# Kernel tuning notes

Hardware: AMD Instinct MI355X
Metric: run time of the kernel (lower is better)

## Reference

```python
"""Interleaved hybrid decoder trunk: RWKV-7 time mixing and DeepSeek-style sparse attention
(lightning indexer + top-k gathered MLA/MQA attention with a shared T5 relative bias), each
followed by a causal depthwise-conv gated FFN, with DeepNorm post-LayerNorm residuals.

Input  x: (BATCH, SEQ, D_MODEL) float32.
Output   : (BATCH, SEQ, D_MODEL).
Layer i uses mixer (i mod 2): even layers RWKV-7, odd layers DSA. All mixing is causal.
"""
import math
import jax, jax.numpy as jnp
from jax import lax

D_MODEL = 1024
BATCH = 32
SEQ = 2048
DEPTH = 4

N_MIXERS = 2
RWKV_HEAD = 64
RWKV_HEADS = D_MODEL // RWKV_HEAD
DECAY_LORA = 64
AAA_LORA = 64
MV_LORA = 32
GATE_LORA = 160
GN_EPS = 64e-5
N_RWKV_BRANCHES = 6
ATT_HEADS = 16
QK_HEAD = 64
V_HEAD = 64
Q_LORA = 256
KV_LORA = 128
IDX_HEADS = 8
IDX_DIM = 64
TOPK_MAX = 256
Q_BLOCK = 128
DSA_IN = Q_LORA + KV_LORA + IDX_DIM + IDX_HEADS
REL_BUCKETS = 32
REL_MAX_DIST = 128
D_FF = 2816
CONV_W = 3
DN_ALPHA = (2 * DEPTH) ** 0.25
DN_BETA = (8 * DEPTH) ** -0.25
LN_EPS = 1e-5


def layer_norm(x, g, b, eps=LN_EPS):
    xf = x.astype(jnp.float32)
    mu = xf.mean(-1, keepdims=True)
    var = jnp.square(xf - mu).mean(-1, keepdims=True)
    return ((xf - mu) * lax.rsqrt(var + eps) * g + b).astype(x.dtype)


def rms_norm(x, g, eps=1e-6):
    xf = x.astype(jnp.float32)
    return (xf * lax.rsqrt(jnp.square(xf).mean(-1, keepdims=True) + eps) * g).astype(x.dtype)


def token_shift(x):
    return jnp.pad(x, ((0, 0), (1, 0), (0, 0)))[:, :-1]


def t5_bucket(dist):
    n = jnp.maximum(dist, 0)
    max_exact = REL_BUCKETS // 2
    nf = jnp.maximum(n, 1).astype(jnp.float32)
    large = max_exact + (jnp.log(nf / max_exact) / math.log(REL_MAX_DIST / max_exact)
                         * (REL_BUCKETS - max_exact)).astype(jnp.int32)
    large = jnp.minimum(large, REL_BUCKETS - 1)
    return jnp.where(n < max_exact, n, large)


def _wkv7_step(state, inp):
    r_t, w_t, k_t, v_t, a_t, b_t = inp
    sa = jnp.einsum('bhvk,bhk->bhv', state, a_t)
    state = (state * w_t[:, :, None, :] + sa[..., None] * b_t[:, :, None, :]
             + v_t[..., None] * k_t[:, :, None, :])
    y = jnp.einsum('bhvk,bhk->bhv', state, r_t)
    return state, y


def rwkv7_time_mix(x, v_first, vres, mix, w_rkv, w0, w1, w2, a0, a1, a2, g1, g2,
                   k_k, k_a, r_k, lnx_g, lnx_b, w_o):
    B, S, D = x.shape
    H, N = RWKV_HEADS, RWKV_HEAD
    f32 = jnp.float32
    xx = token_shift(x) - x
    xm = x[None] + xx[None] * mix[:, None, None, :]
    r, k, v = jnp.einsum('nbsd,nde->nbse', xm[:3], w_rkv)
    xv, xw, xa, xg = xm[2], xm[3], xm[4], xm[5]
    w_log = -jax.nn.softplus(-(w0 + jnp.tanh(xw @ w1) @ w2)) - 0.5
    decay = jnp.exp(-jnp.exp(w_log.astype(f32)))
    if vres is None:
        v_first = v
    else:
        v0, v1, v2 = vres
        v = v + (v_first - v) * jax.nn.sigmoid(v0 + (xv @ v1) @ v2)
    a = jax.nn.sigmoid(a0 + (xa @ a1) @ a2)
    g = jax.nn.sigmoid(xg @ g1) @ g2
    heads = lambda t: t.reshape(B, S, H, N)
    kk = heads(k * k_k).astype(f32)
    kk = kk / jnp.maximum(jnp.sqrt(jnp.sum(kk * kk, -1, keepdims=True)), 1e-12)
    k = k * (1 + (a - 1) * k_a)
    rh, kh, vh, ah = heads(r), heads(k), heads(v), heads(a)
    tm = lambda t: jnp.moveaxis(t.astype(f32), 1, 0)
    xs = (tm(rh), tm(heads(decay)), tm(kh), tm(vh), tm(-kk), tm(kk * ah.astype(f32)))
    state0 = jnp.zeros((B, H, N, N), f32)
    _, y = lax.scan(_wkv7_step, state0, xs)
    y = jnp.moveaxis(y, 0, 1)
    mu = y.mean(-1, keepdims=True)
    var = jnp.square(y - mu).mean(-1, keepdims=True)
    y = ((y - mu) * lax.rsqrt(var + GN_EPS)).reshape(B, S, D) * lnx_g + lnx_b
    bonus = jnp.sum(rh * kh * r_k, -1, keepdims=True) * vh
    y = (y.astype(x.dtype) + bonus.reshape(B, S, D)) * g
    return y @ w_o, v_first


def dsa_attention(x, w_in, q_norm_g, kv_norm_g, w_uq, w_uk, w_uv, w_qidx, kidx_g, kidx_b,
                  rel_bias, w_o):
    B, S, D = x.shape
    H = ATT_HEADS
    topk = min(TOPK_MAX, S // 4)
    h = x @ w_in
    c_q, c_kv, k_idx, w_idx = jnp.split(
        h, [Q_LORA, Q_LORA + KV_LORA, Q_LORA + KV_LORA + IDX_DIM], axis=-1)
    c_q = rms_norm(c_q, q_norm_g)
    c_kv = rms_norm(c_kv, kv_norm_g)
    q = (c_q @ w_uq).reshape(B, S, H, QK_HEAD)
    q_idx = (c_q @ w_qidx).reshape(B, S, IDX_HEADS, IDX_DIM)
    k_idx = layer_norm(k_idx, kidx_g, kidx_b)
    w_idx = w_idx * (IDX_HEADS ** -0.5 * IDX_DIM ** -0.5)
    nb = S // Q_BLOCK
    blk = lambda t: jnp.swapaxes(t.reshape((B, nb, Q_BLOCK) + t.shape[2:]), 0, 1)
    starts = jnp.arange(nb, dtype=jnp.int32) * Q_BLOCK
    key_pos = jnp.arange(S, dtype=jnp.int32)
    qk_scale = QK_HEAD ** -0.5

    def block(args):
        q_b, qi_b, wi_b, t0 = args
        t_pos = t0 + jnp.arange(Q_BLOCK, dtype=jnp.int32)
        s_idx = jnp.einsum('bthd,bsd->bths', qi_b, k_idx)
        score = jnp.einsum('bths,bth->bts', jax.nn.relu(s_idx), wi_b).astype(jnp.float32)
        causal = key_pos[None, :] <= t_pos[:, None]
        score = jnp.where(causal[None], score, -jnp.inf)
        _, sel = lax.top_k(score, topk)
        kv_sel = jax.vmap(lambda c, i: c[i])(c_kv, sel)
        q_abs = jnp.einsum('bthd,hdc->bthc', q_b, w_uk)
        logits = jnp.einsum('bthc,btkc->bhtk', q_abs, kv_sel).astype(jnp.float32) * qk_scale
        dist = t_pos[None, :, None] - sel
        bias = rel_bias[t5_bucket(dist)].astype(jnp.float32)
        logits = logits + jnp.moveaxis(bias, -1, 1)
        logits = jnp.where((dist >= 0)[:, None], logits, -jnp.inf)
        p = jax.nn.softmax(logits, axis=-1).astype(x.dtype)
        o_lat = jnp.einsum('bhtk,btkc->bthc', p, kv_sel)
        o = jnp.einsum('bthc,hcv->bthv', o_lat, w_uv)
        return o.reshape(B, Q_BLOCK, H * V_HEAD)

    o = lax.map(block, (blk(q), blk(q_idx), blk(w_idx), starts))
    o = jnp.swapaxes(o, 0, 1).reshape(B, S, H * V_HEAD)
    return o @ w_o


def conv_ffn(x, w_up, conv_w, conv_b, w_down):
    S = x.shape[1]
    u = x @ w_up
    up = jnp.pad(u, ((0, 0), (CONV_W - 1, 0), (0, 0)))
    u = sum(up[:, j:j + S] * conv_w[j] for j in range(CONV_W)) + conv_b
    gate, val = jnp.split(u, 2, axis=-1)
    return (jax.nn.silu(gate) * val) @ w_down


def setup_inputs(seed: int = 0) -> dict:
    key = jax.random.key(seed)
    ks = iter(jax.random.split(key, 64))
    f32 = jnp.float32
    n = lambda shape, scale: scale * jax.random.normal(next(ks), shape, f32)
    D, H, N = D_MODEL, RWKV_HEADS, RWKV_HEAD
    n_rwkv = (DEPTH + 1) // 2
    n_dsa = DEPTH // 2
    n_vres = max(n_rwkv - 1, 0)
    return {
        "x": n((BATCH, SEQ, D), 1.0),
        "ln_g": 1.0 + n((DEPTH, 2, D), 0.02),
        "ln_b": n((DEPTH, 2, D), 0.02),
        "rwkv_mix": jax.random.uniform(next(ks), (n_rwkv, N_RWKV_BRANCHES, D), f32),
        "rwkv_w_rkv": n((n_rwkv, 3, D, D), D ** -0.5),
        "rwkv_w0": -1.5 + n((n_rwkv, D), 1.0),
        "rwkv_w1": n((n_rwkv, D, DECAY_LORA), D ** -0.5),
        "rwkv_w2": n((n_rwkv, DECAY_LORA, D), 0.5 * DECAY_LORA ** -0.5),
        "rwkv_a0": n((n_rwkv, D), 0.1),
        "rwkv_a1": n((n_rwkv, D, AAA_LORA), D ** -0.5),
        "rwkv_a2": n((n_rwkv, AAA_LORA, D), 0.5 * AAA_LORA ** -0.5),
        "rwkv_v0": n((n_vres, D), 0.1),
        "rwkv_v1": n((n_vres, D, MV_LORA), D ** -0.5),
        "rwkv_v2": n((n_vres, MV_LORA, D), 0.5 * MV_LORA ** -0.5),
        "rwkv_g1": n((n_rwkv, D, GATE_LORA), D ** -0.5),
        "rwkv_g2": n((n_rwkv, GATE_LORA, D), GATE_LORA ** -0.5),
        "rwkv_k_k": 0.85 + n((n_rwkv, D), 0.05),
        "rwkv_k_a": 1.0 + n((n_rwkv, D), 0.05),
        "rwkv_r_k": n((n_rwkv, H, N), 0.1),
        "rwkv_lnx_g": 1.0 + n((n_rwkv, D), 0.02),
        "rwkv_lnx_b": n((n_rwkv, D), 0.02),
        "rwkv_w_o": n((n_rwkv, D, D), DN_BETA * D ** -0.5),
        "dsa_w_in": n((n_dsa, D, DSA_IN), D ** -0.5),
        "dsa_q_norm_g": 1.0 + n((n_dsa, Q_LORA), 0.02),
        "dsa_kv_norm_g": 1.0 + n((n_dsa, KV_LORA), 0.02),
        "dsa_w_uq": n((n_dsa, Q_LORA, ATT_HEADS * QK_HEAD), Q_LORA ** -0.5),
        "dsa_w_uk": n((n_dsa, ATT_HEADS, QK_HEAD, KV_LORA), KV_LORA ** -0.5),
        "dsa_w_uv": n((n_dsa, ATT_HEADS, KV_LORA, V_HEAD), KV_LORA ** -0.5),
        "dsa_w_qidx": n((n_dsa, Q_LORA, IDX_HEADS * IDX_DIM), Q_LORA ** -0.5),
        "dsa_kidx_g": 1.0 + n((n_dsa, IDX_DIM), 0.02),
        "dsa_kidx_b": n((n_dsa, IDX_DIM), 0.02),
        "dsa_w_o": n((n_dsa, ATT_HEADS * V_HEAD, D), DN_BETA * (ATT_HEADS * V_HEAD) ** -0.5),
        "rel_bias": n((REL_BUCKETS, ATT_HEADS), 0.5),
        "ffn_w_up": n((DEPTH, D, 2 * D_FF), D ** -0.5),
        "ffn_conv_w": n((DEPTH, CONV_W, 2 * D_FF), CONV_W ** -0.5),
        "ffn_conv_b": n((DEPTH, 2 * D_FF), 0.02),
        "ffn_w_down": n((DEPTH, D_FF, D), DN_BETA * D_FF ** -0.5),
    }


def reference(x, ln_g, ln_b, rwkv_mix, rwkv_w_rkv, rwkv_w0, rwkv_w1, rwkv_w2, rwkv_a0, rwkv_a1,
              rwkv_a2, rwkv_v0, rwkv_v1, rwkv_v2, rwkv_g1, rwkv_g2, rwkv_k_k, rwkv_k_a, rwkv_r_k,
              rwkv_lnx_g, rwkv_lnx_b, rwkv_w_o, dsa_w_in, dsa_q_norm_g, dsa_kv_norm_g, dsa_w_uq,
              dsa_w_uk, dsa_w_uv, dsa_w_qidx, dsa_kidx_g, dsa_kidx_b, dsa_w_o, rel_bias,
              ffn_w_up, ffn_conv_w, ffn_conv_b, ffn_w_down):
    v_first = None
    for i in range(DEPTH):
        j = i // N_MIXERS
        if i % N_MIXERS == 0:
            vres = None if j == 0 else (rwkv_v0[j - 1], rwkv_v1[j - 1], rwkv_v2[j - 1])
            h, v_first = rwkv7_time_mix(
                x, v_first, vres, rwkv_mix[j], rwkv_w_rkv[j], rwkv_w0[j], rwkv_w1[j], rwkv_w2[j],
                rwkv_a0[j], rwkv_a1[j], rwkv_a2[j], rwkv_g1[j], rwkv_g2[j], rwkv_k_k[j],
                rwkv_k_a[j], rwkv_r_k[j], rwkv_lnx_g[j], rwkv_lnx_b[j], rwkv_w_o[j])
        else:
            h = dsa_attention(
                x, dsa_w_in[j], dsa_q_norm_g[j], dsa_kv_norm_g[j], dsa_w_uq[j], dsa_w_uk[j],
                dsa_w_uv[j], dsa_w_qidx[j], dsa_kidx_g[j], dsa_kidx_b[j], rel_bias, dsa_w_o[j])
        x = layer_norm(DN_ALPHA * x + h, ln_g[i, 0], ln_b[i, 0])
        f = conv_ffn(x, ffn_w_up[i], ffn_conv_w[i], ffn_conv_b[i], ffn_w_down[i])
        x = layer_norm(DN_ALPHA * x + f, ln_g[i, 1], ln_b[i, 1])
    return x
```

## Files before the change

### kernel.hip

```cpp
#include <hip/hip_runtime.h>
#include <hip/hip_cooperative_groups.h>
#include <cstdio>
namespace cg = cooperative_groups;

constexpr int EXTRA_SYNC = 0;
#ifndef SINGLE_LAUNCH
#define SINGLE_LAUNCH 1
#endif

#define LAS __attribute__((address_space(3)))
typedef _Float16 h16;
typedef _Float16 h16x8 __attribute__((ext_vector_type(8)));
typedef _Float16 h16x4 __attribute__((ext_vector_type(4)));
typedef _Float16 h16x2 __attribute__((ext_vector_type(2)));
typedef float f32x4 __attribute__((ext_vector_type(4)));
typedef float f32x2 __attribute__((ext_vector_type(2)));
typedef unsigned u32x4 __attribute__((ext_vector_type(4)));
typedef unsigned u32x2 __attribute__((ext_vector_type(2)));

constexpr int DM = 1024, SEQ = 2048, NBATCH = 32, MTOK = NBATCH * SEQ;
constexpr int DFF = 2816;
constexpr size_t MiB = (size_t)1 << 20;
constexpr float DN_ALPHA = 1.6817928305074290f;
constexpr int LDS_BYTES = 147456;
// ... 408 lines not shown
            __syncthreads();
#pragma unroll
            for (int i = 0; i < 8; ++i) {
                const int n = i * 8 + (tid >> 6), k = tid & 63, nn = n0 + n;
                if (nn < J.N) J.dst[(size_t)nn * J.ldd + k0 + k] = (h16)tile[k * 65 + n];
            }
            __syncthreads();
        }
    }
}

__device__ __forceinline__ void wave_sum4(float (&v)[4]) {
#pragma unroll
    for (int o = 32; o > 0; o >>= 1) {
        float t[4];
#pragma unroll
        for (int k = 0; k < 4; ++k) t[k] = __shfl_xor(v[k], o);
#pragma unroll
        for (int k = 0; k < 4; ++k) v[k] += t[k];
    }
}
__device__ __forceinline__ void ln_phase(const Params& p, const float* g, const float* b, bool final_out) {
    const int tid = opaque_tid();
    const int lane = tid & 63, wave = tid >> 6;
    float* tb = p.out;
    h16* x16 = (h16*)(p.ws + OFF_X16);
    f32x4 gg[4], bb[4];
#pragma unroll
    for (int i = 0; i < 4; ++i) { gg[i] = *(const f32x4*)(g + i * 256 + lane * 4); bb[i] = *(const f32x4*)(b + i * 256 + lane * 4); }
    for (int rowb = (blockIdx.x * 8 + wave) * 4; rowb < MTOK; rowb += gridDim.x * 32) {
        f32x4 v[4][4];
        float s[4];
#pragma unroll
        for (int k = 0; k < 4; ++k) {
            s[k] = 0.f;
            if (final_out) {
                const float* rp = tb + (size_t)(rowb + k) * 1024;
#pragma unroll
                for (int i = 0; i < 4; ++i) v[k][i] = *(const f32x4*)(rp + i * 256 + lane * 4);
            } else {
                const h16* hp = (const h16*)tb + (size_t)(rowb + k) * 1024;
#pragma unroll
                for (int i = 0; i < 4; ++i) { const h16x4 hv = *(const h16x4*)(hp + i * 256 + lane * 4); v[k][i] = (f32x4){(float)hv[0], (float)hv[1], (float)hv[2], (float)hv[3]}; }
            }
#pragma unroll
            for (int i = 0; i < 4; ++i) s[k] += (v[k][i][0] + v[k][i][1]) + (v[k][i][2] + v[k][i][3]);
        }
        wave_sum4(s);
        float q[4];
#pragma unroll
        for (int k = 0; k < 4; ++k) {
            s[k] *= (1.0f / 1024.0f); q[k] = 0.f;
#pragma unroll
            for (int i = 0; i < 4; ++i)
#pragma unroll
                for (int jj = 0; jj < 4; ++jj) { const float d = v[k][i][jj] - s[k]; q[k] += d * d; }
        }
        wave_sum4(q);
#pragma unroll
        for (int k = 0; k < 4; ++k) {
            const float rstd = rsqrtf(q[k] * (1.0f / 1024.0f) + 1e-5f);
            const int row = rowb + k;
#pragma unroll
            for (int i = 0; i < 4; ++i) {
                f32x4 y;
#pragma unroll
                for (int jj = 0; jj < 4; ++jj) y[jj] = (v[k][i][jj] - s[k]) * rstd * gg[i][jj] + bb[i][jj];
                if (final_out) *(f32x4*)(tb + (size_t)row * 1024 + i * 256 + lane * 4) = y;
                else { u32x2 w; w.x = pk2(y[0], y[1]); w.y = pk2(y[2], y[3]); *(u32x2*)(x16 + xrow(row) * 1024 + i * 256 + lane * 4) = w; }
            }
        }
    }
}

__device__ __forceinline__ void conv_phase(const Params& p, int layer) {
    const h16* u = (const h16*)(p.ws + F_U16);
    h16* act = (h16*)(p.ws + F_ACT);
    const float* cw = p.in[34] + (size_t)layer * 3 * 5632;
    const float* cb = p.in[35] + (size_t)layer * 5632;
    const size_t gtid = (size_t)blockIdx.x * 512 + opaque_tid(), nth = (size_t)gridDim.x * 512;
    const size_t ntask = (size_t)2048 * 352;
    for (size_t task = gtid; task < ntask; task += nth) {
        const int cgp = (int)(task % 352), rc = (int)(task / 352), f = cgp * 8, r0 = rc * 16;
        float wg[3][8], wv[3][8], bg[8], bv[8];
#pragma unroll
        for (int jj = 0; jj < 3; ++jj)
#pragma unroll
            for (int hlf = 0; hlf < 2; ++hlf) {
                const f32x4 a = *(const f32x4*)(cw + jj * 5632 + f + hlf * 4), c = *(const f32x4*)(cw + jj * 5632 + DFF + f + hlf * 4);
#pragma unroll
                for (int e = 0; e < 4; ++e) { wg[jj][hlf * 4 + e] = a[e]; wv[jj][hlf * 4 + e] = c[e]; }
            }
#pragma unroll
        for (int hlf = 0; hlf < 2; ++hlf) {
            const f32x4 a = *(const f32x4*)(cb + f + hlf * 4), c = *(const f32x4*)(cb + DFF + f + hlf * 4);
#pragma unroll
            for (int e = 0; e < 4; ++e) { bg[hlf * 4 + e] = a[e]; bv[hlf * 4 + e] = c[e]; }
        }
        float g2[8], g1[8], v2[8], v1[8];
#pragma unroll
        for (int e = 0; e < 8; ++e) { g2[e] = 0.f; g1[e] = 0.f; v2[e] = 0.f; v1[e] = 0.f; }
        if ((r0 & 2047) != 0) {
            unpack8(*(const u32x4*)(u + (size_t)(r0 - 2) * 5632 + f), g2); unpack8(*(const u32x4*)(u + (size_t)(r0 - 1) * 5632 + f), g1);
            unpack8(*(const u32x4*)(u + (size_t)(r0 - 2) * 5632 + DFF + f), v2); unpack8(*(const u32x4*)(u + (size_t)(r0 - 1) * 5632 + DFF + f), v1);
        }
#pragma unroll 1
        for (int i0 = 0; i0 < 16; i0 += 4) {
            u32x4 lg[4], lv[4];
#pragma unroll
            for (int i = 0; i < 4; ++i) { const size_t ro = (size_t)(r0 + i0 + i) * 5632; lg[i] = *(const u32x4*)(u + ro + f); lv[i] = *(const u32x4*)(u + ro + DFF + f); }
#pragma unroll
            for (int i = 0; i < 4; ++i) {
                float g0[8], v0[8], o[8];
                unpack8(lg[i], g0); unpack8(lv[i], v0);
#pragma unroll
                for (int e = 0; e < 8; ++e) {
                    const float G = wg[0][e] * g2[e] + wg[1][e] * g1[e] + wg[2][e] * g0[e] + bg[e];
                    const float V = wv[0][e] * v2[e] + wv[1][e] * v1[e] + wv[2][e] * v0[e] + bv[e];
                    o[e] = G * sigmoidf_(G) * V;
                    g2[e] = g1[e]; g1[e] = g0[e]; v2[e] = v1[e]; v1[e] = v0[e];
                }
                *(u32x4*)(act + (size_t)(r0 + i0 + i) * DFF + f) = pack8((f32x4){o[0], o[1], o[2], o[3]}, (f32x4){o[4], o[5], o[6], o[7]});
            }
        }
    }
}

__device__ __forceinline__ void mix_phase(const Params& p, int j) {
    const h16* x16 = (const h16*)(p.ws + OFF_X16);
    h16* xr = (h16*)p.out; h16* xk = (h16*)p.out + (size_t)MTOK * 1024; h16* xv = (h16*)(p.ws + R_G16);
    const float* mix = p.in[3] + j * 6 * 1024;
    const size_t gtid = (size_t)blockIdx.x * 512 + opaque_tid(), nth = (size_t)gridDim.x * 512;
    for (size_t idx = gtid; idx < (size_t)MTOK * 128; idx += nth) {
        const int row = (int)(idx >> 7), c8 = (int)(idx & 127) * 8;
        const h16* xp = x16 + xrow(row) * 1024 + c8;
        float xc[8], xq[8];
        unpack8(*(const u32x4*)xp, xc); unpack8(*(const u32x4*)(xp - 1024), xq);
#pragma unroll
        for (int e = 0; e < 8; ++e) xq[e] -= xc[e];
        const size_t o = (size_t)row * 1024 + c8;
#pragma unroll
        for (int bsel = 0; bsel < 3; ++bsel) {
            const f32x4 m0 = *(const f32x4*)(mix + bsel * 1024 + c8), m1 = *(const f32x4*)(mix + bsel * 1024 + c8 + 4);
            f32x4 a, b;
#pragma unroll
            for (int e = 0; e < 4; ++e) { a[e] = xc[e] + xq[e] * m0[e]; b[e] = xc[4 + e] + xq[4 + e] * m1[e]; }
            h16* dst = bsel == 0 ? xr : (bsel == 1 ? xk : xv);
            *(u32x4*)(dst + o) = pack8(a, b);
        }
    }
}

__device__ __forceinline__ float dppf(float x, const int ctrl_sel) {
    const int v = __builtin_bit_cast(int, x);
    int r;
    if (ctrl_sel == 0) r = __builtin_amdgcn_update_dpp(0, v, 0xB1, 0xF, 0xF, true);
    else if (ctrl_sel == 1) r = __builtin_amdgcn_update_dpp(0, v, 0x4E, 0xF, 0xF, true);
    else if (ctrl_sel == 2) r = __builtin_amdgcn_update_dpp(0, v, 0x141, 0xF, 0xF, true);
    else r = __builtin_amdgcn_update_dpp(0, v, 0x140, 0xF, 0xF, true);
    return __builtin_bit_cast(float, r);
}
__device__ __forceinline__ float red4(float x) { x += dppf(x, 0); x += dppf(x, 1); return x; }
__device__ __forceinline__ float red16(float x) { x += dppf(x, 0); x += dppf(x, 1); x += dppf(x, 2); x += dppf(x, 3); return x; }
__device__ __forceinline__ void unpack4(u32x2 w, float* f) {
    h16x4 h = __builtin_bit_cast(h16x4, w);
#pragma unroll
    for (int i = 0; i < 4; ++i) f[i] = (float)h[i];
}
constexpr int SCAN_BUF = 8256;
__device__ __forceinline__ void scan_phase(const Params& p, int j, unsigned char* smem) {
    const int tid = opaque_tid();
    const int wave = tid >> 6, lane = tid & 63, slot = wave >> 2, w4 = wave & 3;
    float* LB = (float*)smem + slot * (2 * SCAN_BUF);
    const h16* r16 = (const h16*)(p.ws + R_R16);
    const h16* k16 = (const h16*)(p.ws + R_K16);
    const h16* v16 = (j == 0) ? (const h16*)(p.ws + OFF_VF) : (const h16*)(p.ws + R_V16);
    const h16* g16 = (const h16*)(p.ws + R_G16);
    const h16* e16 = (const h16*)p.out;
    const h16* a16 = (const h16*)p.out + (size_t)MTOK * 1024;
    h16* y16 = (h16*)(p.ws + (j == 0 ? R_V16 : OFF_VF));
    const int tp = w4 * 4 + (lane >> 4), k4 = (lane & 15) * 4;
    const int vrow = w4 * 16 + (lane >> 2), kq = lane & 3;
    for (int pair = blockIdx.x; pair < 256; pair += gridDim.x) {
        const int chain = pair * 2 + slot, b = chain >> 4, h = chain & 15;
        const int col = h * 64 + k4;
        const f32x4 c_kk = *(const f32x4*)(p.in[16] + j * 1024 + col), c_ka = *(const f32x4*)(p.in[17] + j * 1024 + col), c_rk = *(const f32x4*)(p.in[18] + j * 1024 + col);
        const f32x4 c_lg = *(const f32x4*)(p.in[19] + j * 1024 + col), c_lb = *(const f32x4*)(p.in[20] + j * 1024 + col);
        f32x2 S[8];
#pragma unroll
        for (int i = 0; i < 8; ++i) S[i] = (f32x2){0.f, 0.f};
        u32x2 pr[6];
        {
            const size_t go = ((size_t)(b * 2048 + tp)) * 1024 + col;
            pr[0] = *(const u32x2*)(r16 + go); pr[1] = *(const u32x2*)(k16 + go); pr[2] = *(const u32x2*)(v16 + go);
            pr[3] = *(const u32x2*)(e16 + go); pr[4] = *(const u32x2*)(a16 + go); pr[5] = *(const u32x2*)(g16 + go);
        }
        for (int ch = 0; ch < 128; ++ch) {
            float* BUF = LB + (ch & 1) * SCAN_BUF;
            float* OPS = BUF; float* VB = BUF + 5120; float* GB = BUF + 6144; float* YB = BUF + 7168; float* BON = BUF + 8192;
            {
                float rf[4], kf[4], vf[4], ef[4], af[4], gf[4];
                unpack4(pr[0], rf); unpack4(pr[1], kf); unpack4(pr[2], vf); unpack4(pr[3], ef); unpack4(pr[4], af); unpack4(pr[5], gf);
                float kk[4]; float ss = 0.f;
#pragma unroll
                for (int i = 0; i < 4; ++i) { kk[i] = kf[i] * c_kk[i]; ss += kk[i] * kk[i]; }
                ss = red16(ss);
                const float inv = 1.0f / fmaxf(sqrtf(ss), 1e-12f);
                f32x4 A4, B4, W4, K4, R4; float bs = 0.f;
#pragma unroll
                for (int i = 0; i < 4; ++i) {
                    const float kn = kk[i] * inv;
                    A4[i] = -kn; B4[i] = kn * af[i];
                    W4[i] = __expf(-ef[i]);
                    const float km = kf[i] * (1.0f + (af[i] - 1.0f) * c_ka[i]);
                    K4[i] = km; R4[i] = rf[i];
                    bs += rf[i] * km * c_rk[i];
                }
                bs = red16(bs);
                float* o = OPS + tp * 320 + k4;
                *(f32x4*)(o) = A4; *(f32x4*)(o + 64) = B4; *(f32x4*)(o + 128) = W4; *(f32x4*)(o + 192) = K4; *(f32x4*)(o + 256) = R4;
                *(f32x4*)(VB + tp * 64 + k4) = (f32x4){vf[0], vf[1], vf[2], vf[3]};
                *(f32x4*)(GB + tp * 64 + k4) = (f32x4){gf[0], gf[1], gf[2], gf[3]};
                if ((lane & 15) == 0) BON[tp] = bs;
            }
            if (ch + 1 < 128) {
                const size_t go = ((size_t)(b * 2048 + (ch + 1) * 16 + tp)) * 1024 + col;
                pr[0] = *(const u32x2*)(r16 + go); pr[1] = *(const u32x2*)(k16 + go); pr[2] = *(const u32x2*)(v16 + go);
                pr[3] = *(const u32x2*)(e16 + go); pr[4] = *(const u32x2*)(a16 + go); pr[5] = *(const u32x2*)(g16 + go);
            }
            __syncthreads();
#pragma unroll 2
            for (int t = 0; t < 16; ++t) {
                const float* op = OPS + t * 320 + kq * 16;
                f32x4 A4[4], B4[4], W4[4], K4[4], R4[4];
#pragma unroll
                for (int i = 0; i < 4; ++i) A4[i] = *(const f32x4*)(op + i * 4);
#pragma unroll
                for (int i = 0; i < 4; ++i) { W4[i] = *(const f32x4*)(op + 128 + i * 4); B4[i] = *(const f32x4*)(op + 64 + i * 4); K4[i] = *(const f32x4*)(op + 192 + i * 4); }
#pragma unroll
                for (int i = 0; i < 4; ++i) R4[i] = *(const f32x4*)(op + 256 + i * 4);
                const float vv = VB[t * 64 + vrow];
                f32x2 s0 = {0.f, 0.f}, s1 = {0.f, 0.f};
#pragma unroll
                for (int i = 0; i < 4; ++i) { s0 += S[2 * i] * (f32x2){A4[i][0], A4[i][1]}; s1 += S[2 * i + 1] * (f32x2){A4[i][2], A4[i][3]}; }
                const float sa = red4((s0[0] + s0[1]) + (s1[0] + s1[1]));
                const f32x2 sa2 = {sa, sa}, vv2 = {vv, vv};
#pragma unroll
                for (int i = 0; i < 4; ++i) {
                    S[2 * i] = S[2 * i] * (f32x2){W4[i][0], W4[i][1]} + sa2 * (f32x2){B4[i][0], B4[i][1]} + vv2 * (f32x2){K4[i][0], K4[i][1]};
                    S[2 * i + 1] = S[2 * i + 1] * (f32x2){W4[i][2], W4[i][3]} + sa2 * (f32x2){B4[i][2], B4[i][3]} + vv2 * (f32x2){K4[i][2], K4[i][3]};
                }
                f32x2 y0 = {0.f, 0.f}, y1 = {0.f, 0.f};
#pragma unroll
                for (int i = 0; i < 4; ++i) { y0 += S[2 * i] * (f32x2){R4[i][0], R4[i][1]}; y1 += S[2 * i + 1] * (f32x2){R4[i][2], R4[i][3]}; }
                const float y = red4((y0[0] + y0[1]) + (y1[0] + y1[1]));
                if (kq == 0) YB[t * 64 + vrow] = y;
            }
            __syncthreads();
            {
                const f32x4 y4 = *(const f32x4*)(YB + tp * 64 + k4), v4 = *(const f32x4*)(VB + tp * 64 + k4), g4 = *(const f32x4*)(GB + tp * 64 + k4);
                const float mu = red16((y4[0] + y4[1]) + (y4[2] + y4[3])) * (1.0f / 64.0f);
                float q = 0.f;
#pragma unroll
                for (int i = 0; i < 4; ++i) { const float d = y4[i] - mu; q += d * d; }
                const float rstd = rsqrtf(red16(q) * (1.0f / 64.0f) + 64e-5f);
                const float bon = BON[tp];
                float o[4];
#pragma unroll
                for (int i = 0; i < 4; ++i) o[i] = ((y4[i] - mu) * rstd * c_lg[i] + c_lb[i] + bon * v4[i]) * g4[i];
                u32x2 w; w.x = pk2(o[0], o[1]); w.y = pk2(o[2], o[3]);
                *(u32x2*)(y16 + ((size_t)(b * 2048 + ch * 16 + tp)) * 1024 + col) = w;
            }
        }
        __syncthreads();
    }
}

__device__ __forceinline__ void dsa_norm_phase(const Params& p, int j, unsigned char* smem) {
    const int tid = opaque_tid();
    const int lane = tid & 63, wave = tid >> 6;
    const float* hin = (const float*)(p.ws + D_HIN);
    h16* cq = (h16*)(p.ws + D_CQ); h16* ckv = (h16*)(p.ws + D_CKV); h16* ckvt = (h16*)(p.ws + D_CKVT); h16* kidx = (h16*)(p.ws + D_KIDX);
    float* widx = (float*)(p.ws + D_WIDX);
    const f32x4 gq = *(const f32x4*)(p.in[23] + j * 256 + lane * 4);
    const f32x2 gkv = *(const f32x2*)(p.in[24] + j * 128 + lane * 2);
    const float gi = p.in[29][j * 64 + lane], bi = p.in[30][j * 64 + lane];
    h16* wl = (h16*)(smem + wave * 2048);
    for (int grp = blockIdx.x * 8 + wave; grp < MTOK / 8; grp += gridDim.x * 8) {
        const int r0 = grp * 8;
        for (int i = 0; i < 8; ++i) {
            const int row = r0 + i;
            const float* hp = hin + (size_t)row * 512;
            const f32x4 vq = *(const f32x4*)(hp + lane * 4);
            const f32x2 vk = *(const f32x2*)(hp + 256 + lane * 2);
            const float vi = hp[384 + lane];
            float ssq = wave_sum(vq[0] * vq[0] + vq[1] * vq[1] + vq[2] * vq[2] + vq[3] * vq[3]);
            const float rq = rsqrtf(ssq * (1.0f / 256.0f) + 1e-6f);
            u32x2 w; w.x = pk2(vq[0] * rq * gq[0], vq[1] * rq * gq[1]); w.y = pk2(vq[2] * rq * gq[2], vq[3] * rq * gq[3]);
            *(u32x2*)(cq + (size_t)row * 256 + lane * 4) = w;
            float ssk = wave_sum(vk[0] * vk[0] + vk[1] * vk[1]);
            const float rk = rsqrtf(ssk * (1.0f / 128.0f) + 1e-6f);
            const unsigned wk = pk2(vk[0] * rk * gkv[0], vk[1] * rk * gkv[1]);
            *(unsigned*)(ckv + (size_t)row * 128 + lane * 2) = wk;
            *(unsigned*)(wl + i * 128 + lane * 2) = wk;
            const float mu = wave_sum(vi) * (1.0f / 64.0f);
            const float dv = vi - mu;
            const float var = wave_sum(dv * dv) * (1.0f / 64.0f);
            kidx[(size_t)row * 64 + lane] = (h16)(dv * rsqrtf(var + 1e-5f) * gi + bi);
            if (lane < 8) widx[(size_t)row * 8 + lane] = hp[448 + lane] * 0.044194173824159216f;
        }
        asm volatile("s_waitcnt lgkmcnt(0)" ::: "memory");
        const int b = r0 >> 11, t0 = r0 & 2047;
#pragma unroll
        for (int dd = 0; dd < 2; ++dd) {
            const int d = lane * 2 + dd;
            h16x8 hv;
#pragma unroll
            for (int i = 0; i < 8; ++i) hv[i] = wl[i * 128 + d];
            *(h16x8*)(ckvt + ((size_t)(b * 128 + d)) * 2048 + t0) = hv;
        }
        asm volatile("s_waitcnt lgkmcnt(0)" ::: "memory");
    }
}

constexpr int ROWP = 2052;
__device__ __forceinline__ unsigned fkey(float x) {
    if (x == 0.0f) x = 0.0f;
    const unsigned u = __float_as_uint(x);
    return (u & 0x80000000u) ? ~u : (u | 0x80000000u);
}
__device__ __forceinline__ void dsa_index_phase(const Params& p, unsigned char* smem) {
    const int tid = opaque_tid(), wave = tid >> 6, lane = tid & 63, r = lane & 15, q = lane >> 4;
    float* SC = (float*)smem;
    const h16* qidx = (const h16*)(p.ws + D_QIDX);
    const h16* kidx = (const h16*)(p.ws + D_KIDX);
    const float* widx = (const float*)(p.ws + D_WIDX);
    unsigned short* selout = (unsigned short*)(p.ws + D_MASK);
    for (int qi = blockIdx.x, it = 0; qi < MTOK / 16; qi += gridDim.x, ++it) {
        const int qt = (it & 1) ? ((qi & ~127) | (127 - (qi & 127))) : qi;
        const int row0 = qt * 16, b = row0 >> 11, t0 = row0 & 2047;
        const int nkt = (t0 >> 4) + 1;
        {
            h16x8 qf[8][2]; float wq[8];
#pragma unroll
            for (int h = 0; h < 8; ++h) {
#pragma unroll
                for (int kk = 0; kk < 2; ++kk) qf[h][kk] = *(const h16x8*)(qidx + (size_t)(row0 + r) * 512 + h * 64 + kk * 32 + q * 8);
                wq[h] = widx[(size_t)(row0 + r) * 8 + h];
            }
            for (int kt = wave; kt < nkt; kt += 16) {
                const bool two = (kt + 8 < nkt);
                const int s0 = kt * 16, s1 = two ? s0 + 128 : s0;
                const h16* kp = kidx + (size_t)(b * 2048 + s0 + r) * 64 + q * 8;
                const h16* kp1 = kidx + (size_t)(b * 2048 + s1 + r) * 64 + q * 8;
                const h16x8 k0 = *(const h16x8*)kp, k1 = *(const h16x8*)(kp + 32), k2 = *(const h16x8*)kp1, k3 = *(const h16x8*)(kp1 + 32);
                f32x4 sc = {0.f, 0.f, 0.f, 0.f}, sd = {0.f, 0.f, 0.f, 0.f};
#pragma unroll
                for (int h = 0; h < 8; ++h) {
                    f32x4 acc = {0.f, 0.f, 0.f, 0.f}, acd = {0.f, 0.f, 0.f, 0.f};
                    acc = __builtin_amdgcn_mfma_f32_16x16x32_f16(k0, qf[h][0], acc, 0, 0, 0);
                    acd = __builtin_amdgcn_mfma_f32_16x16x32_f16(k2, qf[h][0], acd, 0, 0, 0);
                    acc = __builtin_amdgcn_mfma_f32_16x16x32_f16(k1, qf[h][1], acc, 0, 0, 0);
                    acd = __builtin_amdgcn_mfma_f32_16x16x32_f16(k3, qf[h][1], acd, 0, 0, 0);
#pragma unroll
                    for (int jj = 0; jj < 4; ++jj) { sc[jj] += fmaxf(acc[jj], 0.f) * wq[h]; sd[jj] += fmaxf(acd[jj], 0.f) * wq[h]; }
                }
                *(f32x4*)(SC + r * ROWP + s0 + q * 4) = sc;
                if (two) *(f32x4*)(SC + r * ROWP + s1 + q * 4) = sd;
            }
        }
        __syncthreads();
        for (int qq = 0; qq < 2; ++qq) {
            const int ql = wave * 2 + qq, t = t0 + ql;
            const float* srow = SC + ql * ROWP;
            const int ni = (t >> 6) + 1;
            unsigned u[32];
#pragma unroll
            for (int i = 0; i < 32; ++i) {
                u[i] = 0u;
                if (i < ni) { const int s = i * 64 + lane; if (s <= t) u[i] = fkey(srow[s]); }
            }
            unsigned short* selrow = selout + (size_t)(row0 + ql) * 256;
            if (t < 256) {
#pragma unroll
                for (int i = 0; i < 4; ++i) { const int pp = i * 64 + lane; selrow[pp] = (unsigned short)(pp <= t ? pp : 0xFFFF); }
            } else {
                unsigned T = 0u;
                for (int bit = 31; bit >= 0; --bit) {
                    const unsigned cand = T | (1u << bit);
                    int c0 = 0, c1 = 0;
                    if (ni <= 16) {
#pragma unroll
                        for (int i = 0; i < 16; i += 2) { c0 += (u[i] >= cand) ? 1 : 0; c1 += (u[i + 1] >= cand) ? 1 : 0; }
                    } else {
#pragma unroll
                        for (int i = 0; i < 32; i += 2) { c0 += (u[i] >= cand) ? 1 : 0; c1 += (u[i + 1] >= cand) ? 1 : 0; }
                    }
                    int c = c0 + c1;
                    c += __builtin_amdgcn_update_dpp(0, c, 0xB1, 0xF, 0xF, true);
                    c += __builtin_amdgcn_update_dpp(0, c, 0x4E, 0xF, 0xF, true);
                    c += __builtin_amdgcn_update_dpp(0, c, 0x141, 0xF, 0xF, true);
                    c += __builtin_amdgcn_update_dpp(0, c, 0x140, 0xF, 0xF, true);
                    const int cnt = __builtin_amdgcn_readlane(c, 0) + __builtin_amdgcn_readlane(c, 16) + __builtin_amdgcn_readlane(c, 32) + __builtin_amdgcn_readlane(c, 48);
                    if (cnt >= 256) T = cand;
                }
                int cgt = 0;
#pragma unroll
                for (int i = 0; i < 32; ++i) if (i < ni) cgt += __popcll(__ballot(u[i] > T));
                const int need = 256 - cgt;
                int running = 0, outpos = 0;
                const unsigned long long lt = (lane == 0) ? 0ull : (~0ull >> (64 - lane));
#pragma unroll
                for (int i = 0; i < 32; ++i) {
                    if (i < ni) {
                        const unsigned long long eq = __ballot(u[i] == T);
                        const int rank = running + __popcll(eq & lt);
                        const bool sel = u[i] > T || (u[i] == T && rank < need);
                        const unsigned long long sm = __ballot(sel);
                        running += __popcll(eq);
                        if (sel) selrow[outpos + __popcll(sm & lt)] = (unsigned short)(i * 64 + lane);
                        outpos += __popcll(sm);
                    }
                }
            }
        }
        __syncthreads();
    }
}

__device__ __forceinline__ float xmax_16_32(float x) {
    const unsigned u = __builtin_bit_cast(unsigned, x);
    auto r = __builtin_amdgcn_permlane16_swap(u, u, false, false);
    float m = fmaxf(__builtin_bit_cast(float, (unsigned)r[0]), __builtin_bit_cast(float, (unsigned)r[1]));
    const unsigned u2 = __builtin_bit_cast(unsigned, m);
    auto r2 = __builtin_amdgcn_permlane32_swap(u2, u2, false, false);
    return fmaxf(__builtin_bit_cast(float, (unsigned)r2[0]), __builtin_bit_cast(float, (unsigned)r2[1]));
}
__device__ __forceinline__ float xsum_16_32(float x) {
    const unsigned u = __builtin_bit_cast(unsigned, x);
    auto r = __builtin_amdgcn_permlane16_swap(u, u, false, false);
    float m = __builtin_bit_cast(float, (unsigned)r[0]) + __builtin_bit_cast(float, (unsigned)r[1]);
    const unsigned u2 = __builtin_bit_cast(unsigned, m);
    auto r2 = __builtin_amdgcn_permlane32_swap(u2, u2, false, false);
    return __builtin_bit_cast(float, (unsigned)r2[0]) + __builtin_bit_cast(float, (unsigned)r2[1]);
}
typedef __fp16 fp16x4_t __attribute__((__vector_size__(4 * sizeof(__fp16))));
__device__ __forceinline__ unsigned off_b(unsigned row, unsigned ch) { return 256u * row + 16u * (ch ^ (((row & 3) << 2) | ((row >> 2) & 3))); }
constexpr int SA_TILE = 8192, SA_BL = 8 * 2 * SA_TILE;
static_assert(SA_BL + 16 * 132 * 4 <= LDS_BYTES, "sparse attention LDS");
__device__ __forceinline__ void dsa_attn_phase(const Params& p, int j, unsigned char* smem) {
    const int tid = opaque_tid(), wave = tid >> 6, lane = tid & 63, r = lane & 15, q = lane >> 4;
    float* BL = (float*)(smem + SA_BL);
    for (int idx = tid; idx < 16 * 129; idx += 512) {
        const int h = idx / 129, d = idx % 129;
        int bk = d;
        if (d >= 16) { bk = 16 + (int)(logf((float)d * (1.0f / 16.0f)) / 2.0794415416798357f * 16.0f); bk = bk > 31 ? 31 : bk; }
        BL[h * 132 + d] = p.in[32][bk * 16 + h] * 1.4426950408889634f;
    }
    __syncthreads();
    const h16* qabs = (const h16*)(p.ws + D_QABS);
    const h16* ckv = (const h16*)(p.ws + D_CKV);
    const unsigned short* sel = (const unsigned short*)(p.ws + D_MASK);
    h16* olatA = (h16*)(p.ws + D_HIN);
    h16* olatB = (h16*)p.out + (size_t)MTOK * 1024;
    unsigned char* tile0 = smem + wave * (2 * SA_TILE);
    const float NINF = -__builtin_inff();
    unsigned wofs[8], kofs[2][4], vofs[8][2];
#pragma unroll
    for (int i = 0; i < 8; ++i) wofs[i] = off_b(8 * q + i, r);
#pragma unroll
    for (int tt = 0; tt < 2; ++tt)
#pragma unroll
        for (int kk = 0; kk < 4; ++kk) kofs[tt][kk] = off_b(8 * (r >> 2) + 4 * tt + (r & 3), 4 * kk + q);
#pragma unroll
    for (int c = 0; c < 8; ++c)
#pragma unroll
        for (int t2 = 0; t2 < 2; ++t2) vofs[c][t2] = off_b(8 * q + 4 * t2 + (r >> 2), 2 * c + ((lane & 3) >> 1)) + 8 * (lane & 1);
    for (int row = blockIdx.x * 8 + wave; row < MTOK; row += gridDim.x * 8) {
        const int b = row >> 11, t = row & 2047;
        const int nvalid = t + 1 < 256 ? t + 1 : 256, ng = (nvalid + 31) >> 5;
        const h16* kg = ckv + (size_t)(b * 2048) * 128;
        const unsigned short* srow = sel + (size_t)row * 256;
        h16x8 qf[4];
#pragma unroll
        for (int kk = 0; kk < 4; ++kk) qf[kk] = *(const h16x8*)(qabs + (size_t)row * 2048 + r * 128 + kk * 32 + q * 8);
        f32x4 O[8];
#pragma unroll
        for (int dt = 0; dt < 8; ++dt) O[dt] = (f32x4){0.f, 0.f, 0.f, 0.f};
        float mrun = NINF, lrun = 0.f;
        u32x4 selv = *(const u32x4*)(srow + 8 * q);
        u32x4 gr[8];
#pragma unroll
        for (int i = 0; i < 8; ++i) {
            unsigned sidx = (selv[i >> 1] >> ((i & 1) * 16)) & 0xFFFFu; sidx = sidx == 0xFFFFu ? 0u : sidx;
            gr[i] = *(const u32x4*)(kg + (size_t)sidx * 128 + r * 8);
        }
        for (int g = 0; g < ng; ++g) {
            unsigned char* tile = tile0 + (g & 1) * SA_TILE;
            const u32x4 selc = selv;
#pragma unroll
            for (int i = 0; i < 8; ++i) *(u32x4*)(tile + wofs[i]) = gr[i];
            if (g + 1 < ng) {
                selv = *(const u32x4*)(srow + (g + 1) * 32 + 8 * q);
#pragma unroll
                for (int i = 0; i < 8; ++i) {
                    unsigned sidx = (selv[i >> 1] >> ((i & 1) * 16)) & 0xFFFFu; sidx = sidx == 0xFFFFu ? 0u : sidx;
                    gr[i] = *(const u32x4*)(kg + (size_t)sidx * 128 + r * 8);
                }
            }
            asm volatile("s_waitcnt lgkmcnt(0)" ::: "memory");
            f32x4 sc[2];
#pragma unroll
            for (int tt = 0; tt < 2; ++tt) {
                f32x4 acc = {0.f, 0.f, 0.f, 0.f};
#pragma unroll
                for (int kk = 0; kk < 4; ++kk) {
                    const h16x8 kf = *(const h16x8*)(tile + kofs[tt][kk]);
                    acc = __builtin_amdgcn_mfma_f32_16x16x32_f16(kf, qf[kk], acc, 0, 0, 0);
                }
                sc[tt] = acc;
            }
            float x[8]; float mx = NINF;
#pragma unroll
            for (int i = 0; i < 8; ++i) {
                const unsigned sidx = (selc[i >> 1] >> ((i & 1) * 16)) & 0xFFFFu;
                int dist = t - (int)sidx; dist = dist < 0 ? 0 : (dist > 128 ? 128 : dist);
                const float v = sc[i >> 2][i & 3] + BL[r * 132 + dist];
                const float xv = (sidx != 0xFFFFu) ? v : NINF;
                x[i] = xv; mx = fmaxf(mx, xv);
            }
            mx = xmax_16_32(mx);
            const float mnew = fmaxf(mrun, mx);
            const float mref = (mnew == NINF) ? 0.f : mnew;
            const float alpha = __builtin_amdgcn_exp2f(mrun - mref);
            mrun = mnew;
            float ps = 0.f; h16x8 pf;
#pragma unroll
            for (int i = 0; i < 8; ++i) { const float pv = __builtin_amdgcn_exp2f(x[i] - mref); ps += pv; pf[i] = (h16)pv; }
            lrun = lrun * alpha + ps;
#pragma unroll
            for (int dt = 0; dt < 8; ++dt) {
                const fp16x4_t lo = __builtin_amdgcn_ds_read_tr16_b64_v4f16((LAS fp16x4_t*)(tile + vofs[dt][0]));
                const fp16x4_t hi = __builtin_amdgcn_ds_read_tr16_b64_v4f16((LAS fp16x4_t*)(tile + vofs[dt][1]));
                const h16x4 l4 = __builtin_bit_cast(h16x4, lo), h4 = __builtin_bit_cast(h16x4, hi);
                const h16x8 vf = {l4[0], l4[1], l4[2], l4[3], h4[0], h4[1], h4[2], h4[3]};
                O[dt] *= alpha;
                O[dt] = __builtin_amdgcn_mfma_f32_16x16x32_f16(vf, pf, O[dt], 0, 0, 0);
            }
        }
        const float inv = 1.0f / xsum_16_32(lrun);
        h16* op = (row < MTOK / 2 ? olatA + (size_t)row * 2048 : olatB + (size_t)(row - MTOK / 2) * 2048) + r * 128 + q * 4;
#pragma unroll
        for (int dt = 0; dt < 8; ++dt) {
            u32x2 w; w.x = pk2(O[dt][0] * inv, O[dt][1] * inv); w.y = pk2(O[dt][2] * inv, O[dt][3] * inv);
            *(u32x2*)(op + dt * 16) = w;
        }
        asm volatile("s_waitcnt lgkmcnt(0)" ::: "memory");
    }
    __syncthreads();
}

constexpr size_t OFF_BAR = 951 * MiB;
__device__ __forceinline__ void grid_bar(unsigned* ctr, unsigned& target, unsigned nblk) {
    asm volatile("s_waitcnt vmcnt(0) lgkmcnt(0)" ::: "memory");
    __syncthreads();
    target += nblk;
    if (threadIdx.x == 0) {
        __builtin_amdgcn_fence(__ATOMIC_RELEASE, "agent");
        asm volatile("s_waitcnt vmcnt(0)" ::: "memory");
        __hip_atomic_fetch_add(ctr, 1u, __ATOMIC_RELAXED, __HIP_MEMORY_SCOPE_AGENT);
        while (__hip_atomic_load(ctr, __ATOMIC_RELAXED, __HIP_MEMORY_SCOPE_AGENT) < target) __builtin_amdgcn_s_sleep(1);
        __builtin_amdgcn_fence(__ATOMIC_ACQUIRE, "agent");
        asm volatile("s_waitcnt vmcnt(0)" ::: "memory");
    }
    __syncthreads();
}

__global__ void __launch_bounds__(512) mega_fwd(Params p) {
    extern __shared__ __attribute__((aligned(16))) unsigned char smem[];
    cg::grid_group grid = cg::this_grid();
    unsigned char* ws = p.ws;
    h16* x16 = (h16*)(ws + OFF_X16);
    unsigned* barctr = (unsigned*)(ws + OFF_BAR);
    unsigned bar_target = 0u;
    for (int ph = p.ph_lo; ph < p.ph_hi; ++ph) {
        const unsigned e = p.prog[ph];
        const int kind = e & 15, L = (e >> 4) & 3, sub = (e >> 6) & 1, j = L >> 1;
        const int nrep = 1 + (int)(e >> 7);
        for (int rep = 0; rep < nrep; ++rep) {
        if (rep) grid_bar(barctr, bar_target, gridDim.x);
        const bool isgemm = (kind == K_R1 || kind == K_R2 || kind == K_R4 || kind == K_F1 || kind == K_F3 || kind == K_D1 || kind == K_D3 || kind == K_D6);
        if (isgemm) {
            const int ngemm = (kind == K_R1) ? 2 : 1;
            for (int gi = 0; gi < ngemm; ++gi) {
            pg8::Gemm g; pg8::Epi E;
            g.M = MTOK; g.N = 1024; g.K = 1024; g.lda = 1024; g.amode = 0; g.pm0 = 0; g.A = x16; g.A2 = x16; g.Bt = x16;
            E.mode = E_RESID; E.pm0 = 0; E.j = j; E.pnoff = 0; E.fin = (L == 3 && kind == K_F3) ? 1 : 0; E.ws = ws; E.out = p.out; E.bias0 = p.in[5] + j * 1024; E.bias1 = p.in[8] + j * 1024; E.bias2 = p.in[11];
            if (kind == K_R1) {
                E.mode = E_RPROJ;
                if (gi == 0) { g.A = (const h16*)p.out; g.A2 = (const h16*)(ws + R_G16); g.Bt = w_rwkv_big(ws, j); g.N = 3072; g.amode = 2; }
                else { g.Bt = w_rwkv_l1(ws, j); g.N = 512; g.K = 2048; g.amode = 1; E.pnoff = 12; }
            } else if (kind == K_R2) {
                g.A = (const h16*)(ws + R_HACT); g.Bt = w_rwkv_l2(ws, j); g.N = (j == 0) ? 3072 : 4096; g.K = 384; g.lda = 384; E.mode = E_LORA2;
            } else if (kind == K_R4) {
                g.A = (const h16*)(ws + (j == 0 ? R_V16 : OFF_VF)); g.Bt = w_rwkv_o(ws, j);
            } else if (kind == K_F1) {
                g.Bt = w_ffn_up(ws, L); g.M = MTOK / 2; g.N = 5632; g.amode = 1; g.pm0 = sub * 128; E.mode = E_ST16;
            } else if (kind == K_F3) {
                g.A = (const h16*)(ws + F_ACT); g.Bt = w_ffn_dn(ws, L); g.M = MTOK / 2; g.K = 2816; g.lda = 2816; E.pm0 = sub * 128;
            } else if (kind == K_D1) {
                g.Bt = w_dsa_in(ws, j); g.N = 512; g.amode = 1; E.mode = E_ST32;
            } else if (kind == K_D3) {
                g.A = (const h16*)(ws + D_CQ); g.Bt = w_dsa_q(ws, j); g.N = 2560; g.K = 256; g.lda = 256; E.mode = E_QPROJ;
            } else {
                g.A = (const h16*)(ws + D_HIN); g.A2 = (const h16*)p.out + (size_t)MTOK * 1024; g.Bt = (const h16*)(ws + OFF_WOV) + (size_t)j * 2097152; g.K = 2048; g.lda = 2048; g.amode = 3;
            }
            pg8::StaticOrder S; S.init(g.M, g.N, (int)gridDim.x, (int)blockIdx.x);
#ifndef NO_GEMM
            pg8::gemm_phase((LAS unsigned char*)smem, g, S, E);
#endif
            }
        } else if (kind == K_PREP) {
#ifndef NO_PREP
            prep_phase(p, smem);
#endif
        } else if (kind == K_R0) {
            mix_phase(p, j);
        } else if (kind == K_R3) {
#ifndef NO_SCAN
            scan_phase(p, j, smem);
#endif
        } else if (kind == K_LN) {
#ifndef NO_LN
            ln_phase(p, p.in[1] + (L * 2 + sub) * 1024, p.in[2] + (L * 2 + sub) * 1024, L == 3 && sub == 1);
#endif
        } else if (kind == K_F2) {
#ifndef NO_CONV
            conv_phase(p, L);
#endif
        } else if (kind == K_D2) {
#ifndef NO_NORM
            dsa_norm_phase(p, j, smem);
#endif
        } else if (kind == K_D4) {
#ifndef NO_INDEX
            dsa_index_phase(p, smem);
#endif
        } else if (kind == K_D5) {
#ifndef NO_ATTN
            dsa_attn_phase(p, j, smem);
#endif
        }
        }
        if (ph + 1 < p.ph_hi) { if (ph == p.ph_lo) grid.sync(); else grid_bar(barctr, bar_target, gridDim.x); for (int xs = 0; xs < EXTRA_SYNC; ++xs) grid_bar(barctr, bar_target, gridDim.x); }
    }
}

extern "C" void kernel_launch(void* const* d_in, const int* in_sizes, int n_in, void* d_out, int out_size, void* d_ws, size_t ws_size, hipStream_t stream) {
    static int grid_blocks = 0;
    if (grid_blocks == 0) {
        if (n_in != 37 || ws_size < WS_NEED || out_size != MTOK * DM) { fprintf(stderr, "kernel_launch: unexpected problem (n_in %d ws %zu out %d)\n", n_in, ws_size, out_size); grid_blocks = -1; return; }
        int dev = 0, cus = 0, per_cu = 0;
        hipGetDevice(&dev);
        hipDeviceGetAttribute(&cus, hipDeviceAttributeMultiprocessorCount, dev);
        if (hipFuncSetAttribute((const void*)mega_fwd, hipFuncAttributeMaxDynamicSharedMemorySize, LDS_BYTES) != hipSuccess) { fprintf(stderr, "kernel_launch: hipFuncSetAttribute failed\n"); grid_blocks = -1; return; }
        hipOccupancyMaxActiveBlocksPerMultiprocessor(&per_cu, (const void*)mega_fwd, 512, LDS_BYTES);
        if (per_cu < 1) { fprintf(stderr, "kernel_launch: occupancy query says %d blocks/CU\n", per_cu); per_cu = 1; }
        (void)hipGetLastError();
        grid_blocks = cus * per_cu;
        fprintf(stderr, "kernel_launch: grid %d (cus %d x %d)\n", grid_blocks, cus, per_cu);
    }
    if (grid_blocks < 0) return;
    Params p{};
    for (int i = 0; i < 37; ++i) p.in[i] = (const float*)d_in[i];
    p.ws = (unsigned char*)d_ws; p.out = (float*)d_out;
    int np = 0;
    constexpr unsigned PROBE_MASK = 0u;
    auto add = [&](int kind, int L, int sub) { p.prog[np++] = (unsigned char)(kind | (L << 4) | (sub << 6) | ((((PROBE_MASK >> kind) & 1u) && !(kind == K_LN && L == 3 && sub == 1)) ? 128 : 0)); };
    add(K_PREP, 0, 0);
    for (int L = 0; L < 4; ++L) {
        if ((L & 1) == 0) { add(K_R0, L, 0); add(K_R1, L, 0); add(K_R2, L, 0); add(K_R3, L, 0); add(K_R4, L, 0); }
        else { add(K_D1, L, 0); add(K_D2, L, 0); add(K_D3, L, 0); add(K_D4, L, 0); add(K_D5, L, 0); add(K_D6, L, 0); }
        add(K_LN, L, 0);
        for (int c = 0; c < 2; ++c) { add(K_F1, L, c); add(K_F2, L, c); add(K_F3, L, c); }
        add(K_LN, L, 1);
    }
#if SINGLE_LAUNCH
    if (hipMemsetAsync((unsigned char*)d_ws + OFF_BAR, 0, 256, stream) != hipSuccess) { fprintf(stderr, "kernel_launch: memset failed\n"); return; }
    p.ph_lo = 0; p.ph_hi = np;
    void* args[] = {&p};
    hipError_t e = hipLaunchCooperativeKernel((const void*)mega_fwd, dim3(grid_blocks), dim3(512), args, LDS_BYTES, stream);
    if (e != hipSuccess) fprintf(stderr, "cooperative launch failed: %s (grid %d)\n", hipGetErrorString(e), grid_blocks);
#else
    for (int ph = 0; ph < np; ++ph) {
        p.ph_lo = ph; p.ph_hi = ph + 1;
        hipLaunchKernelGGL(mega_fwd, dim3(grid_blocks), dim3(512), LDS_BYTES, stream, p);
    }
#endif
}
```

Before: 16.41 ms.

## Replace bitwise top-k threshold search with LDS radix histogram select; drop ckvt transpose

The per-row top-256 threshold in the DSA indexer was found by 32 bisection steps, each counting every candidate key. This change replaces that with a 4-pass, 8-bit radix select: each pass builds a 256-bin histogram in per-wave LDS using atomics, then walks the bins with DPP prefix sums to fix the next byte of the threshold. The intent is to cut the ALU and cross-lane reduction work of the selection. Separately, the LDS-staged transposed copy of the compressed KV (ckvt) is no longer written, which removes a global write stream and an LDS round trip. This is only safe if nothing later reads ckvt, and the LDS atomics may contend when many keys share a bin.

```diff
diff --git a/kernel.hip b/kernel.hip
--- a/kernel.hip
+++ b/kernel.hip
@@ -734,24 +734,12 @@
             const float rk = rsqrtf(ssk * (1.0f / 128.0f) + 1e-6f);
             const unsigned wk = pk2(vk[0] * rk * gkv[0], vk[1] * rk * gkv[1]);
             *(unsigned*)(ckv + (size_t)row * 128 + lane * 2) = wk;
-            *(unsigned*)(wl + i * 128 + lane * 2) = wk;
             const float mu = wave_sum(vi) * (1.0f / 64.0f);
             const float dv = vi - mu;
             const float var = wave_sum(dv * dv) * (1.0f / 64.0f);
             kidx[(size_t)row * 64 + lane] = (h16)(dv * rsqrtf(var + 1e-5f) * gi + bi);
             if (lane < 8) widx[(size_t)row * 8 + lane] = hp[448 + lane] * 0.044194173824159216f;
         }
-        asm volatile("s_waitcnt lgkmcnt(0)" ::: "memory");
-        const int b = r0 >> 11, t0 = r0 & 2047;
-#pragma unroll
-        for (int dd = 0; dd < 2; ++dd) {
-            const int d = lane * 2 + dd;
-            h16x8 hv;
-#pragma unroll
-            for (int i = 0; i < 8; ++i) hv[i] = wl[i * 128 + d];
-            *(h16x8*)(ckvt + ((size_t)(b * 128 + d)) * 2048 + t0) = hv;
-        }
-        asm volatile("s_waitcnt lgkmcnt(0)" ::: "memory");
     }
 }
 
@@ -817,29 +805,42 @@
 #pragma unroll
                 for (int i = 0; i < 4; ++i) { const int pp = i * 64 + lane; selrow[pp] = (unsigned short)(pp <= t ? pp : 0xFFFF); }
             } else {
-                unsigned T = 0u;
-                for (int bit = 31; bit >= 0; --bit) {
-                    const unsigned cand = T | (1u << bit);
-                    int c0 = 0, c1 = 0;
-                    if (ni <= 16) {
-#pragma unroll
-                        for (int i = 0; i < 16; i += 2) { c0 += (u[i] >= cand) ? 1 : 0; c1 += (u[i + 1] >= cand) ? 1 : 0; }
-                    } else {
-#pragma unroll
-                        for (int i = 0; i < 32; i += 2) { c0 += (u[i] >= cand) ? 1 : 0; c1 += (u[i + 1] >= cand) ? 1 : 0; }
+                unsigned* H = (unsigned*)(smem + 16 * ROWP * 4) + wave * 256;
+                unsigned prefix = 0u; int need = 256;
+#pragma unroll 1
+                for (int pass = 0; pass < 4; ++pass) {
+                    const int shift = 24 - 8 * pass;
+                    const unsigned hmask = pass == 0 ? 0u : (0xFFFFFFFFu << (shift + 8));
+                    *(u32x4*)(H + lane * 4) = (u32x4){0u, 0u, 0u, 0u};
+                    asm volatile("s_waitcnt lgkmcnt(0)" ::: "memory");
+#pragma unroll
+                    for (int i = 0; i < 32; ++i) if (i < ni) { const unsigned uu = u[i]; if (uu != 0u && (uu & hmask) == prefix) atomicAdd(H + ((uu >> shift) & 255u), 1u); }
+                    asm volatile("s_waitcnt lgkmcnt(0)" ::: "memory");
+                    const u32x4 hv = *(const u32x4*)(H + lane * 4);
+                    const int tot = (int)(hv.x + hv.y + hv.z + hv.w);
+                    int rs = tot;
+                    rs += __builtin_amdgcn_update_dpp(0, rs, 0xB1, 0xF, 0xF, true);
+                    rs += __builtin_amdgcn_update_dpp(0, rs, 0x4E, 0xF, 0xF, true);
+                    rs += __builtin_amdgcn_update_dpp(0, rs, 0x141, 0xF, 0xF, true);
+                    rs += __builtin_amdgcn_update_dpp(0, rs, 0x140, 0xF, 0xF, true);
+                    int rowsel = 3, above = 0;
+                    {
+                        const int r3 = __builtin_amdgcn_readlane(rs, 48), r2 = __builtin_amdgcn_readlane(rs, 32), r1 = __builtin_amdgcn_readlane(rs, 16);
+                        if (need > r3) { above = r3; rowsel = 2; if (need > above + r2) { above += r2; rowsel = 1; if (need > above + r1) { above += r1; rowsel = 0; } } }
                     }
-                    int c = c0 + c1;
-                    c += __builtin_amdgcn_update_dpp(0, c, 0xB1, 0xF, 0xF, true);
-                    c += __builtin_amdgcn_update_dpp(0, c, 0x4E, 0xF, 0xF, true);
-                    c += __builtin_amdgcn_update_dpp(0, c, 0x141, 0xF, 0xF, true);
-                    c += __builtin_amdgcn_update_dpp(0, c, 0x140, 0xF, 0xF, true);
-                    const int cnt = __builtin_amdgcn_readlane(c, 0) + __builtin_amdgcn_readlane(c, 16) + __builtin_amdgcn_readlane(c, 32) + __builtin_amdgcn_readlane(c, 48);
-                    if (cnt >= 256) T = cand;
-                }
-                int cgt = 0;
-#pragma unroll
-                for (int i = 0; i < 32; ++i) if (i < ni) cgt += __popcll(__ballot(u[i] > T));
-                const int need = 256 - cgt;
+                    int lsel = rowsel * 16;
+                    for (int k = 15; k >= 0; --k) {
+                        const int cl = __builtin_amdgcn_readlane(tot, rowsel * 16 + k);
+                        if (need <= above + cl) { lsel = rowsel * 16 + k; break; }
+                        above += cl;
+                    }
+                    const int b3 = __builtin_amdgcn_readlane((int)hv.w, lsel), b2 = __builtin_amdgcn_readlane((int)hv.z, lsel), b1 = __builtin_amdgcn_readlane((int)hv.y, lsel);
+                    int bsel = 3;
+                    if (need > above + b3) { above += b3; bsel = 2; if (need > above + b2) { above += b2; bsel = 1; if (need > above + b1) { above += b1; bsel = 0; } } }
+                    prefix |= (unsigned)(lsel * 4 + bsel) << shift;
+                    need -= above;
+                }
+                const unsigned T = prefix;
                 int running = 0, outpos = 0;
                 const unsigned long long lt = (lane == 0) ? 0ull : (~0ull >> (64 - lane));
 #pragma unroll
```

New measurement: 15.92 ms. 3.0% less time.
